# Optimization experiments

Hardware: AMD Instinct MI355X
Metric: run time of the kernel (lower is better)

## Reference

```python
"""Hybrid interleaved decoder trunk: DEPTH layers, layer i uses token mixer (i mod 3).

Inputs : x (BATCH, SEQ, D_MODEL), mem (BATCH, N_MEM, D_MODEL), plus learned parameters.
Output : (BATCH, SEQ, D_MODEL).

Layer i (sandwich norm, single sub-layer):
  h = RMSNorm_pre(x)
  [mixer columns | memory-query columns | gate z] = h @ W_in      (one combined projection)
  y = silu(z) * concat(mixer_i(...), memory_cross_attention(q_mem))
  x = x + RMSNorm_post(y @ W_out[i])
mixer 0: chunked causal gMLP spatial gating   u * (W_s v + b), 8 groups x 128x128 lower-triangular W_s
mixer 1: short gated convolution               B * conv3(C * h)
mixer 2: gated DeltaNet (chunked WY delta rule) with short causal conv on q/k/v, per-head decay
"""
import math
import jax
import jax.numpy as jnp
from jax import lax

D_MODEL = 1024
BATCH = 4
SEQ = 8192
DEPTH = 4

N_MEM = 256
N_MIXERS = 3
EPS = 1e-6

D_MIX = D_MODEL
XA_HEADS = 4
XA_HEAD_DIM = 128
D_XA = XA_HEADS * XA_HEAD_DIM
D_CAT = D_MIX + D_XA
D_GATE = D_CAT

GM_CHUNK = 128
GM_GROUPS = 8
GM_GROUP_DIM = D_MIX // GM_GROUPS

SC_WIDTH = 3

DN_HEADS = 8
DN_HEAD_DIM = D_MIX // DN_HEADS
DN_CONV = 4
DN_CHUNK = 64

N_LAYERS_A = (DEPTH + 2) // N_MIXERS
N_LAYERS_B = (DEPTH + 1) // N_MIXERS
N_LAYERS_C = DEPTH // N_MIXERS

A_IN = 2 * D_MIX + D_XA + D_GATE
B_IN = 3 * D_MIX + D_XA + D_GATE
C_IN = 3 * D_MIX + 2 * DN_HEADS + D_XA + D_GATE


def rmsnorm(x, w):
    xf = x.astype(jnp.float32)
    y = xf * lax.rsqrt(jnp.mean(xf * xf, axis=-1, keepdims=True) + EPS)
    return (y * w.astype(jnp.float32)).astype(x.dtype)


def layernorm(x, w, b):
    xf = x.astype(jnp.float32)
    xc = xf - jnp.mean(xf, axis=-1, keepdims=True)
    y = xc * lax.rsqrt(jnp.mean(xc * xc, axis=-1, keepdims=True) + EPS)
    return (y * w.astype(jnp.float32) + b.astype(jnp.float32)).astype(x.dtype)


def l2norm(x):
    xf = x.astype(jnp.float32)
    return xf * lax.rsqrt(jnp.sum(xf * xf, axis=-1, keepdims=True) + EPS)


def causal_depthwise_conv(x, w):
    K = w.shape[0]
    S = x.shape[1]
    xp = jnp.pad(x, ((0, 0), (K - 1, 0), (0, 0)))
    y = xp[:, 0:S] * w[0]
    for k in range(1, K):
        y = y + xp[:, k:k + S] * w[k]
    return y


def memory_attention(q, mem_k, mem_v):
    B, S, _ = q.shape
    qh = q.reshape(B, S, XA_HEADS, XA_HEAD_DIM)
    s = jnp.einsum("bshd,bmhd->bhsm", qh, mem_k).astype(jnp.float32) * (XA_HEAD_DIM ** -0.5)
    p = jax.nn.softmax(s, axis=-1).astype(q.dtype)
    o = jnp.einsum("bhsm,bmhd->bshd", p, mem_v)
    return o.reshape(B, S, D_XA)


def chunked_causal_gmlp(u, v, ln_w, ln_b, w_s, b_s):
    B, S, _ = u.shape
    n_chunks = S // GM_CHUNK
    u = jax.nn.gelu(u)
    v = layernorm(jax.nn.gelu(v), ln_w, ln_b)
    vc = v.reshape(B, n_chunks, GM_CHUNK, GM_GROUPS, GM_GROUP_DIM)
    causal = jnp.tril(jnp.ones((GM_CHUNK, GM_CHUNK), dtype=bool))
    ws = jnp.where(causal[None], w_s, jnp.zeros_like(w_s))
    sp = jnp.einsum("gts,bnsgc->bntgc", ws, vc) + b_s.T[:, :, None]
    return u * sp.reshape(B, S, D_MIX)


def chunk_gated_delta_rule(q, k, v, g, beta):
    B, S, H, D = q.shape
    C = DN_CHUNK
    N = S // C

    def to_chunks(t):
        t = t.reshape((B, N, C, H) + t.shape[3:])
        return jnp.moveaxis(t, 3, 1)

    qc, kc, vc = to_chunks(q), to_chunks(k), to_chunks(v)
    gc, bc = to_chunks(g), to_chunks(beta)
    gcum = jnp.cumsum(gc, axis=-1)
    incl = jnp.tril(jnp.ones((C, C), dtype=bool))
    strict = jnp.tril(jnp.ones((C, C), dtype=bool), k=-1)
    decay = jnp.exp(jnp.where(incl, gcum[..., :, None] - gcum[..., None, :], -jnp.inf))
    kb = kc * bc[..., None]
    a_mat = jnp.where(strict, jnp.einsum("bhnid,bhnjd->bhnij", kb, kc) * decay, 0.0)
    eye = jnp.eye(C, dtype=q.dtype)
    t_mat = lax.linalg.triangular_solve(eye + a_mat, jnp.broadcast_to(eye, a_mat.shape),
                                        left_side=True, lower=True, unit_diagonal=True)
    u_c = jnp.einsum("bhnij,bhnjd->bhnid", t_mat, vc * bc[..., None])
    w_c = jnp.einsum("bhnij,bhnjd->bhnid", t_mat, kb * jnp.exp(gcum)[..., None])
    qk = jnp.einsum("bhnid,bhnjd->bhnij", qc, kc) * decay
    q_dec = qc * jnp.exp(gcum)[..., None]
    k_dec = kc * jnp.exp(gcum[..., -1:] - gcum)[..., None]
    g_last = jnp.exp(gcum[..., -1])
    xs = tuple(jnp.moveaxis(t, 2, 0) for t in (q_dec, qk, u_c, w_c, k_dec, g_last))

    def step(state, inp):
        q_i, qk_i, u_i, w_i, k_i, gl_i = inp
        v_new = u_i - jnp.einsum("bhcd,bhde->bhce", w_i, state)
        o_i = (jnp.einsum("bhcd,bhde->bhce", q_i, state)
               + jnp.einsum("bhij,bhje->bhie", qk_i, v_new))
        state = state * gl_i[..., None, None] + jnp.einsum("bhcd,bhce->bhde", k_i, v_new)
        return state, o_i

    state0 = jnp.zeros((B, H, D, D), dtype=q.dtype)
    _, o = lax.scan(step, state0, xs)
    o = jnp.transpose(o, (1, 0, 3, 2, 4))
    return o.reshape(B, S, H, D)


def gated_deltanet(qkv, a, b, conv_w, a_log, dt_bias, o_norm_w):
    B, S, _ = qkv.shape
    dtype = qkv.dtype
    qkv = jax.nn.silu(causal_depthwise_conv(qkv, conv_w))
    q, k, v = jnp.split(qkv, 3, axis=-1)
    shp = (B, S, DN_HEADS, DN_HEAD_DIM)
    q = l2norm(q.reshape(shp)) * (DN_HEAD_DIM ** -0.5)
    k = l2norm(k.reshape(shp))
    v = v.reshape(shp).astype(jnp.float32)
    beta = jax.nn.sigmoid(b.astype(jnp.float32))
    g = -jnp.exp(a_log.astype(jnp.float32)) * jax.nn.softplus(
        a.astype(jnp.float32) + dt_bias.astype(jnp.float32))
    o = chunk_gated_delta_rule(q, k, v, g, beta)
    o = rmsnorm(o, o_norm_w)
    return o.reshape(B, S, D_MIX).astype(dtype)


def branch_a(h, w_in, ln_w, ln_b, w_s, b_s, mem_k, mem_v):
    u, v, qx, z = jnp.split(h @ w_in, [D_MIX, 2 * D_MIX, 2 * D_MIX + D_XA], axis=-1)
    y = chunked_causal_gmlp(u, v, ln_w, ln_b, w_s, b_s)
    return jnp.concatenate([y, memory_attention(qx, mem_k, mem_v)], axis=-1) * jax.nn.silu(z)


def branch_b(h, w_in, conv_w, mem_k, mem_v):
    bg, cg, hv, qx, z = jnp.split(h @ w_in, [D_MIX, 2 * D_MIX, 3 * D_MIX, 3 * D_MIX + D_XA], axis=-1)
    y = bg * causal_depthwise_conv(cg * hv, conv_w)
    return jnp.concatenate([y, memory_attention(qx, mem_k, mem_v)], axis=-1) * jax.nn.silu(z)


def branch_c(h, w_in, conv_w, a_log, dt_bias, o_norm_w, mem_k, mem_v):
    c0 = 3 * D_MIX
    qkv, a, b, qx, z = jnp.split(
        h @ w_in, [c0, c0 + DN_HEADS, c0 + 2 * DN_HEADS, c0 + 2 * DN_HEADS + D_XA], axis=-1)
    y = gated_deltanet(qkv, a, b, conv_w, a_log, dt_bias, o_norm_w)
    return jnp.concatenate([y, memory_attention(qx, mem_k, mem_v)], axis=-1) * jax.nn.silu(z)


def setup_inputs(seed: int = 0) -> dict:
    key = jax.random.key(seed)
    ks = jax.random.split(key, 20)
    f32 = jnp.float32

    def normal(k, shape, scale):
        return jax.random.normal(k, shape, f32) * scale

    def gain(k, shape):
        return 1.0 + 0.02 * jax.random.normal(k, shape, f32)

    a_coef = jax.random.uniform(ks[17], (N_LAYERS_C, DN_HEADS), f32, 1.0, 16.0)
    dt = jnp.exp(jax.random.uniform(ks[18], (N_LAYERS_C, DN_HEADS), f32,
                                    math.log(1e-3), math.log(1e-1)))
    return {
        "x": normal(ks[0], (BATCH, SEQ, D_MODEL), 1.0),
        "mem": normal(ks[1], (BATCH, N_MEM, D_MODEL), 1.0),
        "mem_norm_w": gain(ks[2], (D_MODEL,)),
        "w_mem_kv": normal(ks[3], (D_MODEL, 2 * D_XA), D_MODEL ** -0.5),
        "norm_pre": gain(ks[4], (DEPTH, D_MODEL)),
        "norm_post": gain(ks[5], (DEPTH, D_MODEL)),
        "w_out": normal(ks[6], (DEPTH, D_CAT, D_MODEL), D_CAT ** -0.5),
        "a_w_in": normal(ks[7], (N_LAYERS_A, D_MODEL, A_IN), D_MODEL ** -0.5),
        "a_ln_w": gain(ks[8], (N_LAYERS_A, D_MIX)),
        "a_ln_b": normal(ks[9], (N_LAYERS_A, D_MIX), 0.02),
        "a_w_s": normal(ks[10], (N_LAYERS_A, GM_GROUPS, GM_CHUNK, GM_CHUNK), 0.5 * GM_CHUNK ** -0.5),
        "a_b_s": gain(ks[11], (N_LAYERS_A, GM_GROUPS, GM_CHUNK)),
        "b_w_in": normal(ks[12], (N_LAYERS_B, D_MODEL, B_IN), D_MODEL ** -0.5),
        "b_conv_w": normal(ks[13], (N_LAYERS_B, SC_WIDTH, D_MIX), SC_WIDTH ** -0.5),
        "c_w_in": normal(ks[14], (N_LAYERS_C, D_MODEL, C_IN), D_MODEL ** -0.5),
        "c_conv_w": normal(ks[15], (N_LAYERS_C, DN_CONV, 3 * D_MIX), DN_CONV ** -0.5),
        "c_a_log": jnp.log(a_coef),
        "c_dt_bias": dt + jnp.log(-jnp.expm1(-dt)),
        "c_o_norm_w": gain(ks[16], (N_LAYERS_C, DN_HEAD_DIM)),
    }


def reference(x, mem, mem_norm_w, w_mem_kv, norm_pre, norm_post, w_out,
              a_w_in, a_ln_w, a_ln_b, a_w_s, a_b_s,
              b_w_in, b_conv_w,
              c_w_in, c_conv_w, c_a_log, c_dt_bias, c_o_norm_w):
    B = mem.shape[0]
    mem_k, mem_v = jnp.split(rmsnorm(mem, mem_norm_w) @ w_mem_kv, 2, axis=-1)
    mem_k = mem_k.reshape(B, N_MEM, XA_HEADS, XA_HEAD_DIM)
    mem_v = mem_v.reshape(B, N_MEM, XA_HEADS, XA_HEAD_DIM)
    for i in range(DEPTH):
        kind, j = i % N_MIXERS, i // N_MIXERS
        h = rmsnorm(x, norm_pre[i])
        if kind == 0:
            y = branch_a(h, a_w_in[j], a_ln_w[j], a_ln_b[j], a_w_s[j], a_b_s[j], mem_k, mem_v)
        elif kind == 1:
            y = branch_b(h, b_w_in[j], b_conv_w[j], mem_k, mem_v)
        else:
            y = branch_c(h, c_w_in[j], c_conv_w[j], c_a_log[j], c_dt_bias[j], c_o_norm_w[j],
                         mem_k, mem_v)
        x = x + rmsnorm(y @ w_out[i], norm_post[i])
    return x
```

## Files before the change

### kernel.hip

```cpp
#include <hip/hip_runtime.h>
#include <hip/hip_cooperative_groups.h>
#include <cstdio>
namespace cg = cooperative_groups;

#define DI __device__ __forceinline__
typedef unsigned short bf16_t;
typedef short bf16x8 __attribute__((ext_vector_type(8)));
typedef float f32x4 __attribute__((ext_vector_type(4)));
typedef unsigned u32x4 __attribute__((ext_vector_type(4)));
typedef unsigned u32x2 __attribute__((ext_vector_type(2)));

constexpr int NTOK = 32768;
constexpr float EPS = 1e-6f;
constexpr int LDS_BYTES = 149568;
constexpr int OPS_STRIDE = 73728;

constexpr size_t SZ_W1A = 2560ull * 1024 * 2, SZ_W1B = 3584ull * 1024 * 2, SZ_W1C = 3840ull * 1024 * 2;
constexpr size_t OFF_W1_0 = 0;
constexpr size_t OFF_W1_1 = OFF_W1_0 + SZ_W1A;
constexpr size_t OFF_W1_2 = OFF_W1_1 + SZ_W1B;
constexpr size_t OFF_W1_3 = OFF_W1_2 + SZ_W1C;
constexpr size_t SZ_W2 = 1536ull * 1024 * 2;
constexpr size_t OFF_W2 = OFF_W1_3 + SZ_W1A;
constexpr size_t OFF_WO = OFF_W2 + 4 * SZ_W2;
constexpr size_t OFF_WM = OFF_WO + 4 * SZ_W2;
constexpr size_t OFF_WS = OFF_WM + 2097152;
constexpr size_t OFF_HMEM = OFF_WS + 524288;
constexpr size_t OFF_KIMG = OFF_HMEM + 2097152;
constexpr size_t OFF_VIMG = OFF_KIMG + 1048576;
constexpr size_t OFF_AB = OFF_VIMG + 1048576;
constexpr size_t OFF_SSQ = OFF_AB + 2097152;
constexpr size_t OFF_GL = OFF_SSQ + 1048576;
constexpr size_t OFF_ST = OFF_GL + 65536;
constexpr size_t OFF_STASH = OFF_ST + 2097152;
constexpr size_t OFF_BAR = OFF_STASH + 131072;
constexpr size_t OFF_PRM = OFF_BAR + 65536;
constexpr size_t OFF_H = OFF_PRM + 131072;
constexpr size_t OFF_MIX = OFF_H + 67108864;
constexpr size_t OFF_BIG = OFF_MIX + 100663296;
constexpr size_t BIG_VT = 67108864, BIG_QX = 134217728, BIG_OPS = 117440512;
static_assert(OFF_BIG + 268435456ull <= 536870912ull, "workspace overflow");

struct Params {
  const float *x, *mem, *mem_norm_w, *w_mem_kv, *norm_pre, *norm_post, *w_out, *a_w_in, *a_ln_w, *a_ln_b, *a_w_s, *a_b_s,
      *b_w_in, *b_conv_w, *c_w_in, *c_conv_w, *c_a_log, *c_dt_bias, *c_o_norm_w;
  float* out;
  char* ws;
};

typedef float f32x2 __attribute__((ext_vector_type(2)));
typedef __bf16 bf16x2_t __attribute__((ext_vector_type(2)));
DI unsigned pk2(float lo, float hi) { f32x2 v = {lo, hi}; bf16x2_t b = __builtin_convertvector(v, bf16x2_t); return __builtin_bit_cast(unsigned, b); }
DI float lo2f(unsigned p) { return __uint_as_float(p << 16); }
DI float hi2f(unsigned p) { return __uint_as_float(p & 0xffff0000u); }
DI float bf2f(bf16_t v) { return __uint_as_float(((unsigned)v) << 16); }
DI bf16_t f2bf(float f) { return (bf16_t)(pk2(f, 0.f) & 0xffffu); }
DI int zoff() { int z; asm volatile("s_mov_b32 %0, 0" : "=s"(z)); return z; }
DI int obid() { int r; asm volatile("s_mov_b32 %0, %1" : "=s"(r) : "s"(blockIdx.x)); return r; }
DI int ogrid() { int r; asm volatile("s_mov_b32 %0, %1" : "=s"(r) : "s"(gridDim.x)); return r; }
template <class T> DI T* lp(T* p) { return (T*)((char*)p + zoff()); }
DI int otid() { int t; asm volatile("v_mov_b32 %0, %1" : "=v"(t) : "v"(threadIdx.x)); return t; }
DI float wsum(float v) {
#pragma unroll
  for (int o = 32; o; o >>= 1) v += __shfl_xor(v, o);
  return v;
}
DI float sigmoidf_(float x) { return __builtin_amdgcn_rcpf(1.f + __expf(-x)); }
// ... 205 lines not shown
DI void conv_seg(const float* __restrict__ src, int ld, int col0, int ncols, bf16_t* __restrict__ dst, int K, char* smem) {
  const int bx_ = obid(), G_ = ogrid(); (void)bx_; (void)G_;
  src = lp(src);
  dst = lp(dst);
  smem += zoff();
  float* tile = (float*)smem;
  const int tid = otid();
  const int ntj = (ncols + 63) >> 6, ntk = K >> 6;
  for (int t = bx_; t < ntj * ntk; t += G_) {
    const int tj = t % ntj, tk = t / ntj;
    {
      const int jj = tid & 63, k0 = tid >> 6;
      const bool ok = (tj * 64 + jj) < ncols;
#pragma unroll
      for (int i = 0; i < 8; i++) {
        const int kk = k0 + 8 * i;
        tile[kk * 65 + jj] = ok ? src[(size_t)(tk * 64 + kk) * ld + col0 + tj * 64 + jj] : 0.f;
      }
    }
    __syncthreads();
    {
      const int kk2 = (tid & 31) * 2, j2 = tid >> 5;
#pragma unroll
      for (int i = 0; i < 4; i++) {
        const int jj = j2 + 16 * i;
        if (tj * 64 + jj < ncols) *(unsigned*)(dst + (size_t)(tj * 64 + jj) * K + tk * 64 + kk2) = pk2(tile[kk2 * 65 + jj], tile[(kk2 + 1) * 65 + jj]);
      }
    }
    __syncthreads();
  }
}

DI void rmsnorm_rows(const float* __restrict__ x, const float* __restrict__ w, bf16_t* __restrict__ h, int nrows) {
  const int bx_ = obid(), G_ = ogrid(); (void)bx_; (void)G_;
  x = lp(x);
  w = lp(w);
  h = lp(h);
  const int lane = otid() & 63, wid = otid() >> 6;
  f32x4 wv[4];
#pragma unroll
  for (int i = 0; i < 4; i++) wv[i] = *(const f32x4*)(w + i * 256 + lane * 4);
  for (int row = bx_ * 8 + wid; row < nrows; row += G_ * 8) {
    f32x4 v[4]; float ss = 0.f;
#pragma unroll
    for (int i = 0; i < 4; i++) { v[i] = *(const f32x4*)(x + (size_t)row * 1024 + i * 256 + lane * 4); ss += v[i][0] * v[i][0] + v[i][1] * v[i][1] + v[i][2] * v[i][2] + v[i][3] * v[i][3]; }
    ss = wsum(ss);
    const float r = rsqrtf(ss * (1.f / 1024.f) + EPS);
#pragma unroll
    for (int i = 0; i < 4; i++)
      *(u32x2*)(h + (size_t)row * 1024 + i * 256 + lane * 4) = (u32x2){pk2(v[i][0] * r * wv[i][0], v[i][1] * r * wv[i][1]), pk2(v[i][2] * r * wv[i][2], v[i][3] * r * wv[i][3])};
  }
}

DI void norm_phase(const bf16_t* __restrict__ O, const float* xin, const bf16_t* xinb, float* xout, bf16_t* xoutb, const float* __restrict__ wpost,
                   const float* __restrict__ wpre, bf16_t* __restrict__ h) {
  const int bx_ = obid(), G_ = ogrid();
  const int lane = otid() & 63, wid = otid() >> 6;
  f32x4 wp[4], wq[4];
#pragma unroll
  for (int i = 0; i < 4; i++) { wp[i] = *(const f32x4*)(wpost + i * 256 + lane * 4); wq[i] = wpre ? *(const f32x4*)(wpre + i * 256 + lane * 4) : (f32x4){0.f, 0.f, 0.f, 0.f}; }
  for (int row = bx_ * 8 + wid; row < NTOK; row += G_ * 8) {
    f32x4 o[4], xv[4]; float ss = 0.f;
#pragma unroll
    for (int i = 0; i < 4; i++) {
      const size_t off = (size_t)row * 1024 + i * 256 + lane * 4;
      { const u32x2 ob = *(const u32x2*)(O + off); o[i] = (f32x4){lo2f(ob[0]), hi2f(ob[0]), lo2f(ob[1]), hi2f(ob[1])}; }
      if (xin) xv[i] = *(const f32x4*)(xin + off);
      else { const u32x2 xb = *(const u32x2*)(xinb + off); xv[i] = (f32x4){lo2f(xb[0]), hi2f(xb[0]), lo2f(xb[1]), hi2f(xb[1])}; }
      ss += o[i][0] * o[i][0] + o[i][1] * o[i][1] + o[i][2] * o[i][2] + o[i][3] * o[i][3];
    }
    ss = wsum(ss);
    const float r = rsqrtf(ss * (1.f / 1024.f) + EPS);
    float s2 = 0.f;
#pragma unroll
    for (int i = 0; i < 4; i++) {
      const size_t off = (size_t)row * 1024 + i * 256 + lane * 4;
#pragma unroll
      for (int j = 0; j < 4; j++) { xv[i][j] += o[i][j] * r * wp[i][j]; s2 += xv[i][j] * xv[i][j]; }
      if (xout) *(f32x4*)(xout + off) = xv[i];
      else *(u32x2*)(xoutb + off) = (u32x2){pk2(xv[i][0], xv[i][1]), pk2(xv[i][2], xv[i][3])};
    }
    if (wpre) {
      s2 = wsum(s2);
      const float r2 = rsqrtf(s2 * (1.f / 1024.f) + EPS);
#pragma unroll
      for (int i = 0; i < 4; i++)
        *(u32x2*)(h + (size_t)row * 1024 + i * 256 + lane * 4) = (u32x2){pk2(xv[i][0] * r2 * wq[i][0], xv[i][1] * r2 * wq[i][1]), pk2(xv[i][2] * r2 * wq[i][2], xv[i][3] * r2 * wq[i][3])};
    }
  }
}

DI void attn_phase(const bf16_t* __restrict__ Q, int ldq, int hfoff  , int nrows, const bf16_t* __restrict__ Kimg, const bf16_t* __restrict__ Vimg,
                   bf16_t* __restrict__ mix, int bid, int nb, char* smem) {
  const int bx_ = obid(), G_ = ogrid(); (void)bx_; (void)G_;
  Q = lp(Q);
  Kimg = lp(Kimg);
  Vimg = lp(Vimg);
  mix = lp(mix);
  smem += zoff();
  const int tid = otid(), lane = tid & 63, wid = tid >> 6, fr = lane & 15, fq = lane >> 4;
  const int items = (nrows >> 9) * 4;
  for (int it = bid; it < items; it += nb) {
    const int head = it & 3, span = it >> 2, lrow0 = span * 512;
    const int tokb = hfoff < 0 ? lrow0 : ((lrow0 >> 12) << 13) + hfoff + (lrow0 & 4095);
    const int b = tokb >> 13;
    const u32x4* ksrc = (const u32x4*)(Kimg + (size_t)(b * 4 + head) * 32768);
    const u32x4* vsrc = (const u32x4*)(Vimg + (size_t)(b * 4 + head) * 32768);
#pragma unroll
    for (int i = 0; i < 8; i++) ((u32x4*)smem)[tid + 512 * i] = ksrc[tid + 512 * i];
#pragma unroll
    for (int i = 0; i < 8; i++) ((u32x4*)(smem + 65536))[tid + 512 * i] = vsrc[tid + 512 * i];
    __syncthreads();
    for (int qi = 0; qi < 4; qi++) {
      const int lr = lrow0 + qi * 128 + wid * 16;
      bf16x8 qf[4];
#pragma unroll
      for (int ks = 0; ks < 4; ks++) qf[ks] = *(const bf16x8*)(Q + (size_t)(lr + fr) * ldq + head * 128 + ks * 32 + fq * 8);
      f32x4 st[16];
#pragma unroll
      for (int mt = 0; mt < 16; mt++) {
        f32x4 a = (f32x4){0.f, 0.f, 0.f, 0.f};
#pragma unroll
        for (int ks = 0; ks < 4; ks++) a = mfma16(*(const bf16x8*)(smem + ((mt * 4 + ks) * 64 + lane) * 16), qf[ks], a);
        st[mt] = a;
        if (mt & 1) __builtin_amdgcn_sched_barrier(0);
      }
      float mx = -3.0e38f;
#pragma unroll
      for (int mt = 0; mt < 16; mt++)
#pragma unroll
        for (int i = 0; i < 4; i++) mx = fmaxf(mx, st[mt][i]);
      mx = fmaxf(mx, __shfl_xor(mx, 16)); mx = fmaxf(mx, __shfl_xor(mx, 32));
      const float sc = 0.08838834764831845f * 1.4426950408889634f;
// ... 98 lines not shown
      }
#pragma unroll
      for (int tt = 0; tt < 2; tt++) {
        const int t = 32 * tq + 16 * tt + fr;
        const size_t tok = (size_t)chunk * 128 + t;
        const float bs = b_s[g * 128 + t];
        u32x2 uuv[8];
#pragma unroll
        for (int ct = 0; ct < 8; ct++) uuv[ct] = *(const u32x2*)(U + tok * 1024 + g * 128 + 16 * ct + 4 * fq);
#pragma unroll
        for (int ct = 0; ct < 8; ct++) {
          const int col = g * 128 + 16 * ct + 4 * fq;
          const u32x2 uu = uuv[ct];
          const f32x4 a = acc[ct][tt];
          *(u32x2*)(mix + tok * 1536 + col) = (u32x2){pk2(lo2f(uu[0]) * (a[0] + bs), hi2f(uu[0]) * (a[1] + bs)), pk2(lo2f(uu[1]) * (a[2] + bs), hi2f(uu[1]) * (a[3] + bs))};
        }
      }
      __builtin_amdgcn_sched_barrier(0);
    }
    __syncthreads();
  }
}

DI void sconv_phase(const bf16_t* __restrict__ R, const float* __restrict__ cw, bf16_t* __restrict__ mix) {
  const int bx_ = obid(), G_ = ogrid(); (void)bx_; (void)G_;
  R = lp(R);
  cw = lp(cw);
  mix = lp(mix);
  for (int idx = bx_ * 512 + otid(); idx < NTOK * 128; idx += G_ * 512) {
    const int row = idx >> 7, c = (idx & 127) * 8, s = row & 8191;
    float acc[8];
#pragma unroll
    for (int j = 0; j < 8; j++) acc[j] = 0.f;
#pragma unroll
    for (int k = 0; k < 3; k++) {
      if (s - 2 + k >= 0) {
        const size_t r2 = (size_t)(row - 2 + k);
        float a[8], b[8]; unpack8(*(const u32x4*)(R + r2 * 3584 + 1024 + c), a); unpack8(*(const u32x4*)(R + r2 * 3584 + 2048 + c), b);
        const f32x4 w0 = *(const f32x4*)(cw + k * 1024 + c), w1 = *(const f32x4*)(cw + k * 1024 + c + 4);
#pragma unroll
        for (int j = 0; j < 4; j++) { acc[j] += w0[j] * a[j] * b[j]; acc[4 + j] += w1[j] * a[4 + j] * b[4 + j]; }
      }
    }
    float g[8]; unpack8(*(const u32x4*)(R + (size_t)row * 3584 + c), g);
    u32x4 o;
#pragma unroll
    for (int j = 0; j < 4; j++) o[j] = pk2(g[2 * j] * acc[2 * j], g[2 * j + 1] * acc[2 * j + 1]);
    *(u32x4*)(mix + (size_t)row * 1536 + c) = o;
  }
}

constexpr int P_SET = 1024 + 3 * 17408;
constexpr int P_AF = 0, P_SET0 = 16384, P_WB = P_SET0 + 2 * P_SET, P_QK = P_WB + 17408, P_END = P_QK + 9216;
constexpr int XST_OFF = P_END;
static_assert(XST_OFF + 64 <= LDS_BYTES, "prep lds");

DI void prep_conv(const bf16_t* __restrict__ R, const float* __restrict__ ab, const float* __restrict__ cw, const float* __restrict__ a_log,
                  const float* __restrict__ dt_bias, float* __restrict__ glbuf, bf16_t* __restrict__ stash, int half, int ci, char* sb, int t0, int nth) {
  float* gc = (float*)sb; float* be = gc + 64; float* eg = gc + 128; float* ek = gc + 192;
  bf16_t* Kb = (bf16_t*)(sb + 1024); bf16_t* Qb = Kb + 64 * 136; bf16_t* Vb = Qb + 64 * 136;
  const int bl = ci >> 9, hh = (ci >> 6) & 7, n = ci & 63;
  const int tokg = bl * 8192 + half * 4096 + n * 64;
  if (t0 < 64) {
    const int lane = t0;
    const float a = ab[(size_t)(tokg + lane) * 16 + hh], bb = ab[(size_t)(tokg + lane) * 16 + 8 + hh];
    const float xs = a + dt_bias[hh];
    const float sp = xs > 20.f ? xs : log1pf(__expf(xs));
    float g = -__expf(a_log[hh]) * sp;
#pragma unroll
    for (int o = 1; o < 64; o <<= 1) { const float t = __shfl_up(g, o); if (lane >= o) g += t; }
    const float gl = __shfl(g, 63);
    gc[lane] = g; be[lane] = sigmoidf_(bb); eg[lane] = __expf(g); ek[lane] = __expf(gl - g);
    if (lane == 63) glbuf[ci] = __expf(gl);
  }
  for (int idx = t0; idx < 512; idx += nth) {
    const int t = idx >> 3, sub = idx & 7;
#pragma unroll
    for (int sec = 0; sec < 3; sec++) {
      const int col0 = sec * 1024 + hh * 128 + sub * 16;
      float acc[16];
#pragma unroll
      for (int j = 0; j < 16; j++) acc[j] = 0.f;
#pragma unroll
      for (int kk = 0; kk < 4; kk++) {
        const int sl = n * 64 + t - 3 + kk;
        if (sl >= 0 || half == 1) {
          const bf16_t* src = sl >= 0 ? R + (size_t)(bl * 4096 + sl) * 3584 + col0
                                      : stash + (size_t)((bl * 8 + hh) * 3 + (sl + 3)) * 384 + sec * 128 + sub * 16;
          float xv[16]; unpack8(*(const u32x4*)src, xv); unpack8(*(const u32x4*)(src + 8), xv + 8);
#pragma unroll
          for (int q4 = 0; q4 < 4; q4++) {
            const f32x4 w = *(const f32x4*)(cw + (size_t)kk * 3072 + col0 + q4 * 4);
#pragma unroll
            for (int j = 0; j < 4; j++) acc[q4 * 4 + j] += w[j] * xv[q4 * 4 + j];
          }
        }
      }
      float ss = 0.f;
#pragma unroll
      for (int j = 0; j < 16; j++) { acc[j] = siluf_(acc[j]); ss += acc[j] * acc[j]; }
      float scale = 1.f;
      if (sec < 2) {
        ss += __shfl_xor(ss, 1); ss += __shfl_xor(ss, 2); ss += __shfl_xor(ss, 4);
        scale = rsqrtf(ss + EPS) * (sec == 0 ? 0.08838834764831845f : 1.f);
      }
      bf16_t* dst = (sec == 0 ? Qb : (sec == 1 ? Kb : Vb)) + t * 136 + sub * 16;
      u32x4 p0, p1;
#pragma unroll
      for (int j = 0; j < 4; j++) { p0[j] = pk2(acc[2 * j] * scale, acc[2 * j + 1] * scale); p1[j] = pk2(acc[8 + 2 * j] * scale, acc[9 + 2 * j] * scale); }
      *(u32x4*)dst = p0; *(u32x4*)(dst + 8) = p1;
      __builtin_amdgcn_sched_barrier(0);
    }
  }
  if (half == 0 && n == 63 && t0 < 144) {
    const int r = t0 / 48, piece = t0 % 48, sec = piece >> 4, c16 = piece & 15;
    *(u32x4*)(stash + (size_t)((bl * 8 + hh) * 3 + r) * 384 + sec * 128 + c16 * 8) =
        *(const u32x4*)(R + (size_t)(bl * 4096 + 4093 + r) * 3584 + sec * 1024 + hh * 128 + c16 * 8);
  }
}

#define LDS_BAR() do { asm volatile("s_waitcnt lgkmcnt(0)" ::: "memory"); __builtin_amdgcn_s_barrier(); asm volatile("" ::: "memory"); } while (0)

DI void prep_phase(const bf16_t* __restrict__ R, const float* __restrict__ ab, const float* __restrict__ cw, const float* __restrict__ a_log,
                   const float* __restrict__ dt_bias, char* __restrict__ ops, float* __restrict__ glbuf, bf16_t* __restrict__ stash, int half, char* smem) {
  const int bx_ = obid(), G_ = ogrid(); (void)bx_; (void)G_;
  R = lp(R);
  ab = lp(ab);
  cw = lp(cw);
  a_log = lp(a_log);
  dt_bias = lp(dt_bias);
  ops = lp(ops);
  glbuf = lp(glbuf);
  stash = lp(stash);
  smem += zoff();
  float* Af = (float*)(smem + P_AF); bf16_t* Wb = (bf16_t*)(smem + P_WB); bf16_t* QKb = (bf16_t*)(smem + P_QK);
  int k = -1;
  for (int ci = bx_ - G_; ci < 2048; ci += G_, k++) {
    const bool live = ci >= 0;
    const int tid = otid(), lane = tid & 63, wid = tid >> 6, fr = lane & 15, fq = lane >> 4;
    char* sb = smem + P_SET0 + (k & 1) * P_SET;
    const float* gc = (const float*)sb; const float* be = gc + 64; const float* eg = gc + 128; const float* ek = gc + 192;
    const bf16_t* Kb = (const bf16_t*)(sb + 1024); const bf16_t* Qb = Kb + 64 * 136; const bf16_t* Vb = Qb + 64 * 136;
    char* op = ops + (size_t)ci * OPS_STRIDE;
    if (live) {
      const int it = wid & 3, which = wid >> 2;
      const bf16_t* X = which ? Qb : Kb;
      bf16x8 af[4];
#pragma unroll
      for (int ks = 0; ks < 4; ks++) af[ks] = *(const bf16x8*)(X + (16 * it + fr) * 136 + 32 * ks + 8 * fq);
#pragma unroll
      for (int jt = 0; jt < 4; jt++) {
        f32x4 a = (f32x4){0.f, 0.f, 0.f, 0.f};
#pragma unroll
        for (int ks = 0; ks < 4; ks++) a = mfma16(af[ks], *(const bf16x8*)(Kb + (16 * jt + fr) * 136 + 32 * ks + 8 * fq), a);
        const int j = 16 * jt + fr;
        const float gj = gc[j];
#pragma unroll
        for (int ii = 0; ii < 4; ii++) {
          const int i = 16 * it + 4 * fq + ii;
          const float dec = __expf(fminf(gc[i] - gj, 0.f));
          if (which == 0) Af[i * 64 + j] = (j < i) ? be[i] * a[ii] * dec : 0.f;
          else QKb[i * 72 + j] = f2bf((j <= i) ? a[ii] * dec : 0.f);
        }
      }
    }
    LDS_BAR();
    if (tid < 256) {
      if (live) {
      const int col = tid;
      float Uv[64];
      const bool isv = col < 128;
      const bf16_t* xs = isv ? (Vb + col) : (Kb + (col - 128));
#pragma unroll
      for (int i = 0; i < 64; i++) { Uv[i] = bf2f(xs[i * 136]) * (be[i] * (isv ? 1.f : eg[i])); asm volatile("" : "+v"(Uv[i])); }
      __builtin_amdgcn_sched_barrier(0);
#pragma unroll
      for (int i = 1; i < 64; i++) {
        float xv = Uv[i], xw = 0.f, xy = 0.f, xz = 0.f;
#pragma unroll
        for (int j4 = 0; j4 < (i + 3) / 4; j4++) {
          const f32x4 a = *(const f32x4*)(Af + i * 64 + j4 * 4);
          if (j4 * 4 + 0 < i) xv -= a[0] * Uv[j4 * 4 + 0];
          if (j4 * 4 + 1 < i) xw -= a[1] * Uv[j4 * 4 + 1];
          if (j4 * 4 + 2 < i) xy -= a[2] * Uv[j4 * 4 + 2];
          if (j4 * 4 + 3 < i) xz -= a[3] * Uv[j4 * 4 + 3];
        }
        Uv[i] = (xv + xw) + (xy + xz);
        __builtin_amdgcn_sched_barrier(0);
      }
      if (col < 128) {
        const int w8 = col >> 4, lo = col & 15;
#pragma unroll
        for (int ct = 0; ct < 4; ct++)
#pragma unroll
          for (int jq = 0; jq < 4; jq++)
            *(u32x2*)(op + 57344 + (((w8 * 4 + ct) * 64 + jq * 16 + lo) * 8)) = (u32x2){pk2(Uv[16 * ct + 4 * jq], Uv[16 * ct + 4 * jq + 1]), pk2(Uv[16 * ct + 4 * jq + 2], Uv[16 * ct + 4 * jq + 3])};
      } else {
#pragma unroll
        for (int i = 0; i < 64; i++) Wb[i * 136 + col - 128] = f2bf(Uv[i]);
      }
      }
    } else {
      const int t2 = tid - 256;
      if (live) {
#pragma unroll
      for (int i = 0; i < 4; i++) {
        const int idx = t2 + 256 * i, frag = idx >> 6, ln = idx & 63, ct = frag >> 2, m = frag & 3, r = ln & 15, jq = ln >> 4;
        const int c = 16 * ct + r, d0 = 32 * m + 4 * jq;
        const u32x2 lo = *(const u32x2*)(Qb + c * 136 + d0), hi = *(const u32x2*)(Qb + c * 136 + d0 + 16);
        const float e = eg[c];
        *(u32x4*)(op + 16384 + idx * 16) = (u32x4){pk2(lo2f(lo[0]) * e, hi2f(lo[0]) * e), pk2(lo2f(lo[1]) * e, hi2f(lo[1]) * e), pk2(lo2f(hi[0]) * e, hi2f(hi[0]) * e), pk2(lo2f(hi[1]) * e, hi2f(hi[1]) * e)};
      }
#pragma unroll
      for (int i = 0; i < 4; i++) {
        const int idx = t2 + 256 * i, frag = idx >> 6, ln = idx & 63, dt = frag >> 1, kk = frag & 1, r = ln & 15, jq = ln >> 4;
        const int d = 16 * dt + r;
        float v[8];
#pragma unroll
        for (int j = 0; j < 8; j++) { const int c = 32 * kk + 16 * (j >> 2) + 4 * jq + (j & 3); v[j] = bf2f(Kb[c * 136 + d]) * ek[c]; }
        *(u32x4*)(op + 40960 + idx * 16) = (u32x4){pk2(v[0], v[1]), pk2(v[2], v[3]), pk2(v[4], v[5]), pk2(v[6], v[7])};
      }
#pragma unroll
      for (int i = 0; i < 2; i++) {
        const int idx = t2 + 256 * i, frag = idx >> 6, ln = idx & 63, ct = frag >> 1, kk = frag & 1, r = ln & 15, jq = ln >> 4;
        const int row = 16 * ct + r, c0 = 32 * kk + 4 * jq;
        const u32x2 lo = *(const u32x2*)(QKb + row * 72 + c0), hi = *(const u32x2*)(QKb + row * 72 + c0 + 16);
        *(u32x4*)(op + 32768 + idx * 16) = (u32x4){lo[0], lo[1], hi[0], hi[1]};
      }
      }
      if (ci + G_ < 2048) prep_conv(R, ab, cw, a_log, dt_bias, glbuf, stash, half, ci + G_, smem + P_SET0 + ((k + 1) & 1) * P_SET, t2, 256);
    }
    LDS_BAR();
    if (live)
#pragma unroll
    for (int i = 0; i < 2; i++) {
      const int idx = tid + 512 * i, frag = idx >> 6, ln = idx & 63, ct = frag >> 2, m = frag & 3, r = ln & 15, jq = ln >> 4;
      const int c = 16 * ct + r, d0 = 32 * m + 4 * jq;
      const u32x2 lo = *(const u32x2*)(Wb + c * 136 + d0), hi = *(const u32x2*)(Wb + c * 136 + d0 + 16);
      *(u32x4*)(op + idx * 16) = (u32x4){lo[0], lo[1], hi[0], hi[1]};
    }
  }
  LDS_BAR();
}

DI void scan_block(const char* __restrict__ ops, const float* __restrict__ glbuf, bf16_t* __restrict__ mix, float* __restrict__ ssq,
                   f32x4* __restrict__ stbuf, int half, char* smem) {
  const int bx_ = obid(), G_ = ogrid(); (void)bx_; (void)G_;
  ops = lp(ops);
  glbuf = lp(glbuf);
  mix = lp(mix);
  ssq = lp(ssq);
  stbuf = lp(stbuf);
  smem += zoff();
  const int tid = otid(), lane = tid & 63, w = tid >> 6, fr = lane & 15, fq = lane >> 4;
  const bool comp = w < 4;
  const int blk = bx_, bl = blk >> 3, hh = blk & 7;
  const int chunk0 = (bl * 8 + hh) * 64;
  const int tokbase = bl * 8192 + half * 4096;
  const char* cp = ops + (size_t)chunk0 * OPS_STRIDE;
  float* part = (float*)(smem + 114688);
#pragma unroll
  for (int i = 0; i < 7; i++) ((u32x4*)smem)[tid + 512 * i] = ((const u32x4*)cp)[tid + 512 * i];
  __syncthreads();
  if (!comp) {
    const int t2 = tid - 256;
    u32x4 sx[14], sy[14];
    {
      const u32x4* np = (const u32x4*)(cp + (size_t)1 * OPS_STRIDE);
#pragma unroll
      for (int i = 0; i < 14; i++) sy[i] = np[t2 + 256 * i];
    }
    for (int n = 0; n < 64; n += 2) {
      if (n + 2 < 64) {
        const u32x4* np = (const u32x4*)(cp + (size_t)(n + 2) * OPS_STRIDE);
#pragma unroll
        for (int i = 0; i < 14; i++) sx[i] = np[t2 + 256 * i];
      }
      {
        u32x4* nb = (u32x4*)(smem + 57344);
#pragma unroll
        for (int i = 0; i < 14; i++) nb[t2 + 256 * i] = sy[i];
      }
      asm volatile("s_waitcnt lgkmcnt(0)" ::: "memory");
// ... 279 lines not shown
    const bool scanblk = (op == 6 || op == 7) && bx < 32;
    if (op == 0 || (op == 6 && !scanblk)) {
      const bf16_t* W1l = (const bf16_t*)(ws + (l == 0 ? OFF_W1_0 : l == 1 ? OFF_W1_1 : l == 2 ? OFF_W1_2 : OFF_W1_3));
      if (kind == 0) {
        EpiA1 e{(bf16_t*)BIG, (bf16_t*)(BIG + BIG_VT), (bf16_t*)(BIG + BIG_QX)};
        gemm_phase(H, W1l, NTOK, 2560, 1024, e, smem);
      } else if (kind == 1) {
        EpiPlain e{(bf16_t*)BIG, 3584};
        gemm_phase(H, W1l, NTOK, 3584, 1024, e, smem);
      } else {
        const int g1h = op == 6 ? 1 : 0;
        EpiC1 e{(bf16_t*)BIG, AB, g1h * 4096};
        gemm_phase(H, W1l, 16384, 3840, 1024, e, smem, g1h * 4096, op == 6 ? G - 32 : -1, bx - 32);
      }
      if (l == 0) {
        EpiMem e{KIMG, VIMG};
        gemm_phase(HMEM, WM, 1024, 1024, 1024, e, smem);
      }
    }
    if (op == 1) prep_phase((const bf16_t*)BIG, AB, PRM + PRM_CCW, PRM + PRM_CALOG, PRM + PRM_CDT, BIG + BIG_OPS, GL, STASH, hf, smem);
    if (op == 2) {
      if (kind == 0) {
        const int j = l / 3;
        gmlp_phase((const bf16_t*)BIG, (const bf16_t*)(BIG + BIG_VT), WS + (size_t)j * 8 * 128 * 128, PRM + PRM_ALNW + j * 1024, PRM + PRM_ALNB + j * 1024,
                   PRM + PRM_ABS + j * 1024, MIX, smem);
      } else {
        sconv_phase((const bf16_t*)BIG, PRM + PRM_BCW, MIX);
      }
    }
    if (scanblk) scan_block(BIG + BIG_OPS, GL, MIX, SSQ, STB, op == 6 ? 0 : 1, smem);
    if (op == 1 || op == 2) {
      const bf16_t* Q; int ldq, tok0, nrows;
      if (kind == 0) { Q = (const bf16_t*)(BIG + BIG_QX); ldq = 512; tok0 = -1; nrows = NTOK; }
      else if (kind == 1) { Q = (const bf16_t*)BIG + 3072; ldq = 3584; tok0 = -1; nrows = NTOK; }
      else { Q = (const bf16_t*)BIG + 3072; ldq = 3584; tok0 = hf * 4096; nrows = 16384; }
      attn_phase(Q, ldq, tok0, nrows, KIMG, VIMG, MIX, bx, G, smem);
    }
    if (op == 3 || op == 8 || (op == 7 && !scanblk)) {
      const int nv = op == 7 ? 2 : 1;
      for (int v = 0; v < nv; v++) {
        const bf16_t* Bz = W2 + (size_t)l * 1536 * 1024;
        int M = NTOK, N = 1536, asplit = -1, col0 = 0;
        if (op == 7 && v == 0) { Bz += (size_t)1024 * 1024; N = 512; col0 = 1024; }
        if ((op == 7 && v == 1) || op == 8) { M = 16384; N = 1024; asplit = op == 8 ? 4096 : 0; }
        EpiGate e{MIX, SSQ, PRM + PRM_CONW, kind == 2 ? 1 : 0, col0, asplit};
        gemm_phase(H, Bz, M, N, 1024, e, smem, asplit, op == 7 ? G - 32 : -1, bx - 32);
      }
    }
    if (op == 4) {
      EpiOut e{(bf16_t*)BIG};
      gemm_phase(MIX, WO + (size_t)l * 1024 * 1536, NTOK, 1024, 1536, e, smem);
    }
    if (op == 5) {
      bf16_t* XB12 = (bf16_t*)p.out; bf16_t* XB3 = (bf16_t*)(BIG + 199229440);
      norm_phase((const bf16_t*)BIG, l == 0 ? p.x : nullptr, l == 0 ? nullptr : (l == 3 ? XB3 : XB12), l == 3 ? p.out : nullptr,
                 l == 3 ? nullptr : (l == 2 ? XB3 : XB12), PRM + PRM_NPOST + l * 1024, l < 3 ? PRM + PRM_NPRE + (l + 1) * 1024 : nullptr, H);
    }
    xcd_barrier(xb);
  }
}

extern "C" void kernel_launch(void* const* d_in, const int* in_sizes, int n_in, void* d_out, int out_size, void* d_ws, size_t ws_size,
                              hipStream_t stream) {
  static int grid_blocks = 0;
  if (!grid_blocks) {
    int dev = 0, cus = 0, per_cu = 0;
    (void)hipGetDevice(&dev);
    (void)hipDeviceGetAttribute(&cus, hipDeviceAttributeMultiprocessorCount, dev);
    (void)hipOccupancyMaxActiveBlocksPerMultiprocessor(&per_cu, mega_kernel, 512, 0);
    if (per_cu > 1) per_cu = 1;
    if (per_cu < 1) per_cu = 1;
    grid_blocks = cus * per_cu;
  }
  Params p{};
  p.x = (const float*)d_in[0]; p.mem = (const float*)d_in[1]; p.mem_norm_w = (const float*)d_in[2]; p.w_mem_kv = (const float*)d_in[3];
  p.norm_pre = (const float*)d_in[4]; p.norm_post = (const float*)d_in[5]; p.w_out = (const float*)d_in[6]; p.a_w_in = (const float*)d_in[7];
  p.a_ln_w = (const float*)d_in[8]; p.a_ln_b = (const float*)d_in[9]; p.a_w_s = (const float*)d_in[10]; p.a_b_s = (const float*)d_in[11];
  p.b_w_in = (const float*)d_in[12]; p.b_conv_w = (const float*)d_in[13]; p.c_w_in = (const float*)d_in[14]; p.c_conv_w = (const float*)d_in[15];
  p.c_a_log = (const float*)d_in[16]; p.c_dt_bias = (const float*)d_in[17]; p.c_o_norm_w = (const float*)d_in[18];
  p.out = (float*)d_out;
  p.ws = (char*)d_ws;
  (void)hipMemsetAsync((char*)d_ws + OFF_BAR, 0, XCD_BAR_WORDS * sizeof(unsigned), stream);
  void* args[] = {&p};
  hipError_t e = hipLaunchCooperativeKernel((void*)mega_kernel, dim3(grid_blocks), dim3(512), args, 0, stream);
  if (e != hipSuccess) fprintf(stderr, "cooperative launch failed: %s (grid %d)\n", hipGetErrorString(e), grid_blocks);
}
```

Before: 3.636 ms.

## Stage conv weights in LDS, prefetch triangular solve rows, keep residual in fp32

Three independent changes. Per-head depthwise conv weights for the DeltaNet prep are now double-buffered in LDS and loaded one chunk ahead, and the raw conv inputs are all loaded before the arithmetic begins. The forward-substitution loop prefetches the next row of the A matrix into registers while the current row is being solved. The residual stream between layers is now kept in fp32 in the output buffer instead of bf16 scratch, which adds memory traffic but removes the bf16 rounding; this also needs more LDS per block.

Measured after the change: 3.507 ms. -3.6%, faster.

```diff
diff --git a/kernel.hip b/kernel.hip
--- a/kernel.hip
+++ b/kernel.hip
@@ -12,7 +12,7 @@
 
 constexpr int NTOK = 32768;
 constexpr float EPS = 1e-6f;
-constexpr int LDS_BYTES = 149568;
+constexpr int LDS_BYTES = 161856;
 constexpr int OPS_STRIDE = 73728;
 
 constexpr size_t SZ_W1A = 2560ull * 1024 * 2, SZ_W1B = 3584ull * 1024 * 2, SZ_W1C = 3840ull * 1024 * 2;
@@ -324,9 +324,14 @@
   }
 }
 
-DI void norm_phase(const bf16_t* __restrict__ O, const float* xin, const bf16_t* xinb, float* xout, bf16_t* xoutb, const float* __restrict__ wpost,
-                   const float* __restrict__ wpre, bf16_t* __restrict__ h) {
-  const int bx_ = obid(), G_ = ogrid();
+DI void norm_phase(const bf16_t* __restrict__ O, const float* xin, float* xout, const float* __restrict__ wpost, const float* __restrict__ wpre, bf16_t* __restrict__ h) {
+  const int bx_ = obid(), G_ = ogrid(); (void)bx_; (void)G_;
+  O = lp(O);
+  xin = lp(xin);
+  xout = lp(xout);
+  wpost = lp(wpost);
+  wpre = lp(wpre);
+  h = lp(h);
   const int lane = otid() & 63, wid = otid() >> 6;
   f32x4 wp[4], wq[4];
 #pragma unroll
@@ -335,10 +340,8 @@
     f32x4 o[4], xv[4]; float ss = 0.f;
 #pragma unroll
     for (int i = 0; i < 4; i++) {
-      const size_t off = (size_t)row * 1024 + i * 256 + lane * 4;
-      { const u32x2 ob = *(const u32x2*)(O + off); o[i] = (f32x4){lo2f(ob[0]), hi2f(ob[0]), lo2f(ob[1]), hi2f(ob[1])}; }
-      if (xin) xv[i] = *(const f32x4*)(xin + off);
-      else { const u32x2 xb = *(const u32x2*)(xinb + off); xv[i] = (f32x4){lo2f(xb[0]), hi2f(xb[0]), lo2f(xb[1]), hi2f(xb[1])}; }
+      { const u32x2 ob = *(const u32x2*)(O + (size_t)row * 1024 + i * 256 + lane * 4); o[i] = (f32x4){lo2f(ob[0]), hi2f(ob[0]), lo2f(ob[1]), hi2f(ob[1])}; }
+      xv[i] = *(const f32x4*)(xin + (size_t)row * 1024 + i * 256 + lane * 4);
       ss += o[i][0] * o[i][0] + o[i][1] * o[i][1] + o[i][2] * o[i][2] + o[i][3] * o[i][3];
     }
     ss = wsum(ss);
@@ -346,11 +349,9 @@
     float s2 = 0.f;
 #pragma unroll
     for (int i = 0; i < 4; i++) {
-      const size_t off = (size_t)row * 1024 + i * 256 + lane * 4;
 #pragma unroll
       for (int j = 0; j < 4; j++) { xv[i][j] += o[i][j] * r * wp[i][j]; s2 += xv[i][j] * xv[i][j]; }
-      if (xout) *(f32x4*)(xout + off) = xv[i];
-      else *(u32x2*)(xoutb + off) = (u32x2){pk2(xv[i][0], xv[i][1]), pk2(xv[i][2], xv[i][3])};
+      *(f32x4*)(xout + (size_t)row * 1024 + i * 256 + lane * 4) = xv[i];
     }
     if (wpre) {
       s2 = wsum(s2);
@@ -555,10 +556,18 @@
 
 constexpr int P_SET = 1024 + 3 * 17408;
 constexpr int P_AF = 0, P_SET0 = 16384, P_WB = P_SET0 + 2 * P_SET, P_QK = P_WB + 17408, P_END = P_QK + 9216;
-constexpr int XST_OFF = P_END;
+constexpr int P_WL = P_END;
+constexpr int XST_OFF = P_END + 2 * 6144;
 static_assert(XST_OFF + 64 <= LDS_BYTES, "prep lds");
 
-DI void prep_conv(const bf16_t* __restrict__ R, const float* __restrict__ ab, const float* __restrict__ cw, const float* __restrict__ a_log,
+DI void prep_loadw(const float* __restrict__ cw, int ci, float* wl, int t0, int nth) {
+  const int hh = (ci >> 6) & 7;
+  for (int i = t0; i < 384; i += nth) {
+    const int sec = i >> 7, kk = (i >> 5) & 3, c4 = i & 31;
+    *(f32x4*)(wl + i * 4) = *(const f32x4*)(cw + (size_t)kk * 3072 + sec * 1024 + hh * 128 + c4 * 4);
+  }
+}
+DI void prep_conv(const bf16_t* __restrict__ R, const float* __restrict__ ab, const float* wl, const float* __restrict__ a_log,
                   const float* __restrict__ dt_bias, float* __restrict__ glbuf, bf16_t* __restrict__ stash, int half, int ci, char* sb, int t0, int nth) {
   float* gc = (float*)sb; float* be = gc + 64; float* eg = gc + 128; float* ek = gc + 192;
   bf16_t* Kb = (bf16_t*)(sb + 1024); bf16_t* Qb = Kb + 64 * 136; bf16_t* Vb = Qb + 64 * 136;
@@ -578,25 +587,33 @@
   }
   for (int idx = t0; idx < 512; idx += nth) {
     const int t = idx >> 3, sub = idx & 7;
-#pragma unroll
-    for (int sec = 0; sec < 3; sec++) {
-      const int col0 = sec * 1024 + hh * 128 + sub * 16;
-      float acc[16];
-#pragma unroll
-      for (int j = 0; j < 16; j++) acc[j] = 0.f;
+    u32x4 raw[3][4][2];
+#pragma unroll
+    for (int sec = 0; sec < 3; sec++)
 #pragma unroll
       for (int kk = 0; kk < 4; kk++) {
         const int sl = n * 64 + t - 3 + kk;
         if (sl >= 0 || half == 1) {
-          const bf16_t* src = sl >= 0 ? R + (size_t)(bl * 4096 + sl) * 3584 + col0
+          const bf16_t* src = sl >= 0 ? R + (size_t)(bl * 4096 + sl) * 3584 + sec * 1024 + hh * 128 + sub * 16
                                       : stash + (size_t)((bl * 8 + hh) * 3 + (sl + 3)) * 384 + sec * 128 + sub * 16;
-          float xv[16]; unpack8(*(const u32x4*)src, xv); unpack8(*(const u32x4*)(src + 8), xv + 8);
-#pragma unroll
-          for (int q4 = 0; q4 < 4; q4++) {
-            const f32x4 w = *(const f32x4*)(cw + (size_t)kk * 3072 + col0 + q4 * 4);
-#pragma unroll
-            for (int j = 0; j < 4; j++) acc[q4 * 4 + j] += w[j] * xv[q4 * 4 + j];
-          }
+          raw[sec][kk][0] = *(const u32x4*)src; raw[sec][kk][1] = *(const u32x4*)(src + 8);
+        } else {
+          raw[sec][kk][0] = (u32x4){0u, 0u, 0u, 0u}; raw[sec][kk][1] = (u32x4){0u, 0u, 0u, 0u};
+        }
+      }
+#pragma unroll
+    for (int sec = 0; sec < 3; sec++) {
+      float acc[16];
+#pragma unroll
+      for (int j = 0; j < 16; j++) acc[j] = 0.f;
+#pragma unroll
+      for (int kk = 0; kk < 4; kk++) {
+        float xv[16]; unpack8(raw[sec][kk][0], xv); unpack8(raw[sec][kk][1], xv + 8);
+#pragma unroll
+        for (int q4 = 0; q4 < 4; q4++) {
+          const f32x4 w = *(const f32x4*)(wl + (sec * 4 + kk) * 128 + sub * 16 + q4 * 4);
+#pragma unroll
+          for (int j = 0; j < 4; j++) acc[q4 * 4 + j] += w[j] * xv[q4 * 4 + j];
         }
       }
       float ss = 0.f;
@@ -612,8 +629,8 @@
 #pragma unroll
       for (int j = 0; j < 4; j++) { p0[j] = pk2(acc[2 * j] * scale, acc[2 * j + 1] * scale); p1[j] = pk2(acc[8 + 2 * j] * scale, acc[9 + 2 * j] * scale); }
       *(u32x4*)dst = p0; *(u32x4*)(dst + 8) = p1;
-      __builtin_amdgcn_sched_barrier(0);
-    }
+    }
+    __builtin_amdgcn_sched_barrier(0);
   }
   if (half == 0 && n == 63 && t0 < 144) {
     const int r = t0 / 48, piece = t0 % 48, sec = piece >> 4, c16 = piece & 15;
@@ -637,6 +654,9 @@
   stash = lp(stash);
   smem += zoff();
   float* Af = (float*)(smem + P_AF); bf16_t* Wb = (bf16_t*)(smem + P_WB); bf16_t* QKb = (bf16_t*)(smem + P_QK);
+  float* WL = (float*)(smem + P_WL);
+  if (bx_ < 2048) prep_loadw(cw, bx_, WL, otid(), 512);
+  LDS_BAR();
   int k = -1;
   for (int ci = bx_ - G_; ci < 2048; ci += G_, k++) {
     const bool live = ci >= 0;
@@ -677,12 +697,19 @@
 #pragma unroll
       for (int i = 0; i < 64; i++) { Uv[i] = bf2f(xs[i * 136]) * (be[i] * (isv ? 1.f : eg[i])); asm volatile("" : "+v"(Uv[i])); }
       __builtin_amdgcn_sched_barrier(0);
+      f32x4 ac[16], an[16];
+      ac[0] = *(const f32x4*)(Af + 1 * 64);
 #pragma unroll
       for (int i = 1; i < 64; i++) {
+        if (i + 1 < 64) {
+#pragma unroll
+          for (int j4 = 0; j4 < (i + 1 + 3) / 4; j4++) an[j4] = *(const f32x4*)(Af + (i + 1) * 64 + j4 * 4);
+        }
+        __builtin_amdgcn_sched_barrier(0);
         float xv = Uv[i], xw = 0.f, xy = 0.f, xz = 0.f;
 #pragma unroll
         for (int j4 = 0; j4 < (i + 3) / 4; j4++) {
-          const f32x4 a = *(const f32x4*)(Af + i * 64 + j4 * 4);
+          const f32x4 a = ac[j4];
           if (j4 * 4 + 0 < i) xv -= a[0] * Uv[j4 * 4 + 0];
           if (j4 * 4 + 1 < i) xw -= a[1] * Uv[j4 * 4 + 1];
           if (j4 * 4 + 2 < i) xy -= a[2] * Uv[j4 * 4 + 2];
@@ -690,6 +717,10 @@
         }
         Uv[i] = (xv + xw) + (xy + xz);
         __builtin_amdgcn_sched_barrier(0);
+        if (i + 1 < 64) {
+#pragma unroll
+          for (int j4 = 0; j4 < (i + 1 + 3) / 4; j4++) ac[j4] = an[j4];
+        }
       }
       if (col < 128) {
         const int w8 = col >> 4, lo = col & 15;
@@ -731,7 +762,8 @@
         *(u32x4*)(op + 32768 + idx * 16) = (u32x4){lo[0], lo[1], hi[0], hi[1]};
       }
       }
-      if (ci + G_ < 2048) prep_conv(R, ab, cw, a_log, dt_bias, glbuf, stash, half, ci + G_, smem + P_SET0 + ((k + 1) & 1) * P_SET, t2, 256);
+      if (ci + G_ < 2048) prep_conv(R, ab, WL + ((k + 1) & 1) * 1536, a_log, dt_bias, glbuf, stash, half, ci + G_, smem + P_SET0 + ((k + 1) & 1) * P_SET, t2, 256);
+      if (ci + 2 * G_ < 2048) prep_loadw(cw, ci + 2 * G_, WL + (k & 1) * 1536, t2, 256);
     }
     LDS_BAR();
     if (live)
@@ -1117,9 +1149,7 @@
       gemm_phase(MIX, WO + (size_t)l * 1024 * 1536, NTOK, 1024, 1536, e, smem);
     }
     if (op == 5) {
-      bf16_t* XB12 = (bf16_t*)p.out; bf16_t* XB3 = (bf16_t*)(BIG + 199229440);
-      norm_phase((const bf16_t*)BIG, l == 0 ? p.x : nullptr, l == 0 ? nullptr : (l == 3 ? XB3 : XB12), l == 3 ? p.out : nullptr,
-                 l == 3 ? nullptr : (l == 2 ? XB3 : XB12), PRM + PRM_NPOST + l * 1024, l < 3 ? PRM + PRM_NPRE + (l + 1) * 1024 : nullptr, H);
+      norm_phase((const bf16_t*)BIG, l == 0 ? p.x : p.out, p.out, PRM + PRM_NPOST + l * 1024, l < 3 ? PRM + PRM_NPRE + (l + 1) * 1024 : nullptr, H);
     }
     xcd_barrier(xb);
   }
```
